# Kernel optimization log

Hardware: AMD Instinct MI355X
Metric: run time of the kernel (lower is better)

The kernel has to match this reference:

```python
"""Two-layer hybrid backbone for a diffusion / flow-matching generator over latent tokens.

The residual stream holds latent tokens x (BATCH, SEQ, D_MODEL) and context tokens ctx (BATCH, CTX_LEN, D_MODEL).
Both pass through the SAME layer weights. Latent tokens are modulated adaLN-style by SiLU(c) (c: (BATCH, D_MODEL));
context tokens by SiLU(c_ctx) (c_ctx: (D_MODEL,)) through the same per-layer linear map.
Even layers: one combined input projection feeding (A) multi-head latent attention (low-rank q / kv compression,
decoupled rotary key with 2-D axial rotary over the latent grid, QK-norm) and (B) a short gated depthwise
width-3 convolution; head-group outputs are concatenated into one output projection.
Odd layers: (C) Fourier token mixing: per channel group, real part of the orthonormal 2-D DFT over
(positions, group channels), followed by a linear map.
Every layer is followed by a dense SwiGLU FFN. Latent queries attend in one softmax to all latent keys plus all
context keys; context queries attend to context keys only; convolution and Fourier treat the two sequences separately.
Output: latent stream (BATCH, SEQ, D_MODEL).
"""
import jax, jax.numpy as jnp
from jax import lax

D_MODEL = 1024
BATCH = 2
SEQ = 8192
DEPTH = 2

GRID_W = 64
CTX_LEN = 256
N_EVEN = (DEPTH + 1) // 2
N_ODD = DEPTH // 2

MLA_HEADS = 8
QK_NOPE_DIM = 64
QK_ROPE_DIM = 32
QK_HEAD_DIM = QK_NOPE_DIM + QK_ROPE_DIM
V_HEAD_DIM = 64
Q_LORA_RANK = 384
KV_LORA_RANK = 256
QK_SCALE = QK_HEAD_DIM ** -0.5
ROPE_BASE = 10000.0
BLOCK_Q = 128
CONV_GROUPS = 8
CONV_GROUP_DIM = 64
CONV_DIM = CONV_GROUPS * CONV_GROUP_DIM
CONV_WIDTH = 3
CONV_OFFSET = Q_LORA_RANK + KV_LORA_RANK + QK_ROPE_DIM
IN_PROJ_DIM = CONV_OFFSET + 3 * CONV_DIM
MIX_OUT_DIM = MLA_HEADS * V_HEAD_DIM + CONV_DIM
FOURIER_GROUPS = 4
FOURIER_GROUP_DIM = D_MODEL // FOURIER_GROUPS
D_FF = ((8 * D_MODEL + 3 * 256 - 1) // (3 * 256)) * 256
EPS = 1e-6


def rmsnorm(x, g):
    xf = x.astype(jnp.float32)
    y = xf * lax.rsqrt(jnp.mean(xf * xf, axis=-1, keepdims=True) + EPS)
    return (y * g.astype(jnp.float32)).astype(x.dtype)


def axial_angles(T):
    rows = T // GRID_W
    row = jnp.broadcast_to(jnp.arange(rows)[:, None], (rows, GRID_W)).reshape(-1).astype(jnp.float32)
    col = jnp.broadcast_to(jnp.arange(GRID_W)[None, :], (rows, GRID_W)).reshape(-1).astype(jnp.float32)
    half = QK_ROPE_DIM // 2
    inv = 1.0 / (ROPE_BASE ** (jnp.arange(0, half, 2, dtype=jnp.float32) / half))
    return row[:, None] * inv, col[:, None] * inv


def rotate(x, ang):
    cos = jnp.cos(ang)[:, None, :].astype(x.dtype)
    sin = jnp.sin(ang)[:, None, :].astype(x.dtype)
    x1, x2 = jnp.split(x, 2, axis=-1)
    return jnp.concatenate([x1 * cos - x2 * sin, x2 * cos + x1 * sin], axis=-1)


def axial_rope(x, ang_row, ang_col):
    half = QK_ROPE_DIM // 2
    return jnp.concatenate([rotate(x[..., :half], ang_row), rotate(x[..., half:], ang_col)], axis=-1)


def mla_qkv(proj, q_norm_g, kv_norm_g, w_uq, w_ukv, q_gain, k_gain, angles):
    B, T, _ = proj.shape
    cq = proj[..., :Q_LORA_RANK]
    ckv = proj[..., Q_LORA_RANK:Q_LORA_RANK + KV_LORA_RANK]
    k_pe = proj[..., Q_LORA_RANK + KV_LORA_RANK:CONV_OFFSET]
    q = (rmsnorm(cq, q_norm_g) @ w_uq).reshape(B, T, MLA_HEADS, QK_HEAD_DIM)
    kv = (rmsnorm(ckv, kv_norm_g) @ w_ukv).reshape(B, T, MLA_HEADS, QK_NOPE_DIM + V_HEAD_DIM)
    k_nope, v = kv[..., :QK_NOPE_DIM], kv[..., QK_NOPE_DIM:]
    k = jnp.concatenate([k_nope, jnp.broadcast_to(k_pe[:, :, None, :], (B, T, MLA_HEADS, QK_ROPE_DIM))], axis=-1)
    q = rmsnorm(q, q_gain)
    k = rmsnorm(k, k_gain)
    if angles is not None:
        ang_row, ang_col = angles
        q = jnp.concatenate([q[..., :QK_NOPE_DIM], axial_rope(q[..., QK_NOPE_DIM:], ang_row, ang_col)], axis=-1)
        k = jnp.concatenate([k[..., :QK_NOPE_DIM], axial_rope(k[..., QK_NOPE_DIM:], ang_row, ang_col)], axis=-1)
    return q, k, v


def attend(q, k, v):
    s = jnp.einsum('bqhd,bkhd->bhqk', q, k, preferred_element_type=jnp.float32) * QK_SCALE
    p = jax.nn.softmax(s, axis=-1)
    return jnp.einsum('bhqk,bkhd->bqhd', p.astype(v.dtype), v)


def attend_blocked(q, k, v):
    B, S, H, D = q.shape
    nb = S // BLOCK_Q
    qb = q.reshape(B, nb, BLOCK_Q, H, D).transpose(1, 0, 2, 3, 4)
    ob = lax.map(lambda qi: attend(qi, k, v), qb)
    return ob.transpose(1, 0, 2, 3, 4).reshape(B, S, H * V_HEAD_DIM)


def short_conv(p, conv_w):
    b_gate, c_gate, u = jnp.split(p, 3, axis=-1)
    z = c_gate * u
    T = z.shape[1]
    zp = jnp.pad(z, ((0, 0), (1, 1), (0, 0)))
    y = zp[:, 0:T] * conv_w[0] + zp[:, 1:T + 1] * conv_w[1] + zp[:, 2:T + 2] * conv_w[2]
    return b_gate * y


def even_mixer(h_lat, h_ctx, w_in, q_norm_g, kv_norm_g, w_uq, w_ukv, q_gain, k_gain, conv_w, w_o, with_ctx_out):
    B, S, _ = h_lat.shape
    L = h_ctx.shape[1]
    p_lat = h_lat @ w_in
    p_ctx = h_ctx @ w_in
    q_l, k_l, v_l = mla_qkv(p_lat, q_norm_g, kv_norm_g, w_uq, w_ukv, q_gain, k_gain, axial_angles(S))
    q_c, k_c, v_c = mla_qkv(p_ctx, q_norm_g, kv_norm_g, w_uq, w_ukv, q_gain, k_gain, None)
    k_all = jnp.concatenate([k_l, k_c], axis=1)
    v_all = jnp.concatenate([v_l, v_c], axis=1)
    a_l = attend_blocked(q_l, k_all, v_all)
    s_l = short_conv(p_lat[..., CONV_OFFSET:], conv_w)
    out_l = jnp.concatenate([a_l, s_l], axis=-1) @ w_o
    if not with_ctx_out:
        return out_l, None
    a_c = attend(q_c, k_c, v_c).reshape(B, L, MLA_HEADS * V_HEAD_DIM)
    s_c = short_conv(p_ctx[..., CONV_OFFSET:], conv_w)
    out_c = jnp.concatenate([a_c, s_c], axis=-1) @ w_o
    return out_l, out_c


def fourier_mixer(h, w_f):
    B, T, _ = h.shape
    hg = h.astype(jnp.float32).reshape(B, T, FOURIER_GROUPS, FOURIER_GROUP_DIM)
    f = jnp.fft.fft2(hg, axes=(1, 3), norm="ortho").real
    return f.reshape(B, T, D_MODEL).astype(h.dtype) @ w_f


def swiglu(h, w1, w3, w2):
    return (jax.nn.silu(h @ w1) * (h @ w3)) @ w2


def ada(cvec, w, b):
    return jnp.split(jax.nn.silu(cvec) @ w + b, 6, axis=-1)


def setup_inputs(seed: int = 0) -> dict:
    key = jax.random.key(seed)
    ks = jax.random.split(key, 24)
    nrm = jax.random.normal
    f32 = jnp.float32
    D = D_MODEL
    return {
        "x": nrm(ks[0], (BATCH, SEQ, D), f32),
        "c": nrm(ks[1], (BATCH, D), f32),
        "ctx": nrm(ks[2], (BATCH, CTX_LEN, D), f32),
        "c_ctx": nrm(ks[3], (D,), f32),
        "ada_w": nrm(ks[4], (DEPTH, D, 6 * D), f32) * D ** -0.5,
        "ada_b": nrm(ks[5], (DEPTH, 6 * D), f32) * 0.01,
        "norm1_g": 1.0 + 0.02 * nrm(ks[6], (DEPTH, D), f32),
        "norm2_g": 1.0 + 0.02 * nrm(ks[7], (DEPTH, D), f32),
        "w_in": nrm(ks[8], (N_EVEN, D, IN_PROJ_DIM), f32) * D ** -0.5,
        "q_norm_g": 1.0 + 0.02 * nrm(ks[9], (N_EVEN, Q_LORA_RANK), f32),
        "kv_norm_g": 1.0 + 0.02 * nrm(ks[10], (N_EVEN, KV_LORA_RANK), f32),
        "w_uq": nrm(ks[11], (N_EVEN, Q_LORA_RANK, MLA_HEADS * QK_HEAD_DIM), f32) * Q_LORA_RANK ** -0.5,
        "w_ukv": nrm(ks[12], (N_EVEN, KV_LORA_RANK, MLA_HEADS * (QK_NOPE_DIM + V_HEAD_DIM)), f32) * KV_LORA_RANK ** -0.5,
        "q_gain": 1.0 + 0.02 * nrm(ks[13], (N_EVEN, QK_HEAD_DIM), f32),
        "k_gain": 1.0 + 0.02 * nrm(ks[14], (N_EVEN, QK_HEAD_DIM), f32),
        "conv_w": nrm(ks[15], (N_EVEN, CONV_WIDTH, CONV_DIM), f32) * CONV_WIDTH ** -0.5,
        "w_o": nrm(ks[16], (N_EVEN, MIX_OUT_DIM, D), f32) * MIX_OUT_DIM ** -0.5,
        "w_fourier": nrm(ks[17], (N_ODD, D, D), f32) * D ** -0.5,
        "ffn_w1": nrm(ks[18], (DEPTH, D, D_FF), f32) * D ** -0.5,
        "ffn_w3": nrm(ks[19], (DEPTH, D, D_FF), f32) * D ** -0.5,
        "ffn_w2": nrm(ks[20], (DEPTH, D_FF, D), f32) * D_FF ** -0.5,
    }


def reference(x, c, ctx, c_ctx, ada_w, ada_b, norm1_g, norm2_g, w_in, q_norm_g, kv_norm_g, w_uq, w_ukv,
              q_gain, k_gain, conv_w, w_o, w_fourier, ffn_w1, ffn_w3, ffn_w2):
    for i in range(DEPTH):
        last = i == DEPTH - 1
        j = i // 2
        sh1, sc1, g1, sh2, sc2, g2 = [m[:, None, :] for m in ada(c, ada_w[i], ada_b[i])]
        csh1, csc1, cg1, csh2, csc2, cg2 = ada(c_ctx, ada_w[i], ada_b[i])
        h_l = rmsnorm(x, norm1_g[i]) * (1 + sc1) + sh1
        if i % 2 == 0:
            h_c = rmsnorm(ctx, norm1_g[i]) * (1 + csc1) + csh1
            out_l, out_c = even_mixer(h_l, h_c, w_in[j], q_norm_g[j], kv_norm_g[j], w_uq[j], w_ukv[j],
                                      q_gain[j], k_gain[j], conv_w[j], w_o[j], not last)
        else:
            out_l = fourier_mixer(h_l, w_fourier[j])
            out_c = None
            if not last:
                h_c = rmsnorm(ctx, norm1_g[i]) * (1 + csc1) + csh1
                out_c = fourier_mixer(h_c, w_fourier[j])
        x = x + g1 * out_l
        x = x + g2 * swiglu(rmsnorm(x, norm2_g[i]) * (1 + sc2) + sh2, ffn_w1[i], ffn_w3[i], ffn_w2[i])
        if not last:
            ctx = ctx + cg1 * out_c
            ctx = ctx + cg2 * swiglu(rmsnorm(ctx, norm2_g[i]) * (1 + csc2) + csh2, ffn_w1[i], ffn_w3[i], ffn_w2[i])
    return x
```

## Files before the change

kernel.hip:

```cpp
#include <hip/hip_runtime.h>
#include <hip/hip_cooperative_groups.h>
#include <cstdio>
#include <cstdint>
namespace cg = cooperative_groups;
#ifndef PROBE_SYNC
#define PROBE_SYNC 1
#endif
#ifndef PROBE_ATTN
#define PROBE_ATTN 1
#endif
#ifndef PROBE_FFNUP
#define PROBE_FFNUP 1
#endif

#define LAS __attribute__((address_space(3)))
typedef unsigned short bf16_t;
typedef short bf16x8 __attribute__((ext_vector_type(8)));
typedef short s16x4 __attribute__((ext_vector_type(4)));
typedef float f32x4 __attribute__((ext_vector_type(4)));
typedef float f32x16 __attribute__((ext_vector_type(16)));
typedef unsigned u32x4 __attribute__((ext_vector_type(4)));
typedef unsigned u32x2 __attribute__((ext_vector_type(2)));
typedef float f32x2 __attribute__((ext_vector_type(2)));

// ... 167 lines not shown
#undef PG8_SCHED
}

typedef f32x4 Acc[2][2][4][2];
struct EpiBf16 {
    bf16_t* O; int ldc; int ncols;
    __device__ __forceinline__ void operator()(const Acc& acc, const Unit& u, int wr, int wc, int fr, int fq) const {
        const int row0 = u.pm * BM + wr * 64 + fr, col0 = u.pn * BM + wc * 32 + 8 * fq;
#pragma unroll
        for (int ai = 0; ai < 2; ++ai)
#pragma unroll
            for (int m = 0; m < 4; ++m) { bf16_t* rowp = O + (size_t)(row0 + ai * HALF + m * 16) * ldc + col0;
#pragma unroll
                for (int bj = 0; bj < 2; ++bj) { const f32x4 v0 = acc[ai][bj][m][0], v1 = acc[ai][bj][m][1];
                    u32x4 w; w.x = cvt_pk_bf16(v0[0], v0[1]); w.y = cvt_pk_bf16(v0[2], v0[3]); w.z = cvt_pk_bf16(v1[0], v1[1]); w.w = cvt_pk_bf16(v1[2], v1[3]);
                    if (col0 + bj * HALF < ncols) *(u32x4*)(rowp + bj * HALF) = w; } }
    }
};
__device__ __forceinline__ void ld8(const float* p, f32x4& a, f32x4& b) { a = *(const f32x4*)p; b = *(const f32x4*)(p + 4); }
__device__ __forceinline__ void ld8(const bf16_t* p, f32x4& a, f32x4& b) { const u32x4 w = *(const u32x4*)p; a = (f32x4){bflo(w.x), bfhi(w.x), bflo(w.y), bfhi(w.y)}; b = (f32x4){bflo(w.z), bfhi(w.z), bflo(w.w), bfhi(w.w)}; }
__device__ __forceinline__ void st8(float* p, const f32x4& a, const f32x4& b) { *(f32x4*)p = a; *(f32x4*)(p + 4) = b; }
__device__ __forceinline__ void st8(bf16_t* p, const f32x4& a, const f32x4& b) { u32x4 w; w.x = cvt_pk_bf16(a[0], a[1]); w.y = cvt_pk_bf16(a[2], a[3]); w.z = cvt_pk_bf16(b[0], b[1]); w.w = cvt_pk_bf16(b[2], b[3]); *(u32x4*)p = w; }
template <class TR, class TO> struct EpiResid {
    const TR* res; TO* out; const float* gate0; int gstride;
    __device__ __forceinline__ void operator()(const Acc& acc, const Unit& u, int wr, int wc, int fr, int fq) const {
        const int row0 = u.pm * BM + wr * 64 + fr, col0 = u.pn * BM + wc * 32 + 8 * fq;
        const float* gp = gate0 + (size_t)(u.pm >> 5) * gstride + col0;
        f32x4 g[2][2];
#pragma unroll
        for (int bj = 0; bj < 2; ++bj)
#pragma unroll
            for (int n = 0; n < 2; ++n) g[bj][n] = *(const f32x4*)(gp + bj * HALF + 4 * n);
#pragma unroll
        for (int ai = 0; ai < 2; ++ai)
#pragma unroll
            for (int m = 0; m < 4; ++m) { const size_t off = (size_t)(row0 + ai * HALF + m * 16) * 1024 + col0;
#pragma unroll
                for (int bj = 0; bj < 2; ++bj) { f32x4 r0, r1; ld8(res + off + bj * HALF, r0, r1);
                    st8(out + off + bj * HALF, r0 + g[bj][0] * acc[ai][bj][m][0], r1 + g[bj][1] * acc[ai][bj][m][1]); } }
    }
};
struct EpiSwiglu {
    bf16_t* H;
    __device__ __forceinline__ void operator()(const Acc& acc, const Unit& u, int wr, int wc, int fr, int fq) const {
        const int row0 = u.pm * BM + wr * 64 + fr, col0 = u.pn * HALF + wc * 32 + 8 * fq;
#pragma unroll
        for (int ai = 0; ai < 2; ++ai)
#pragma unroll
            for (int m = 0; m < 4; ++m) { bf16_t* rowp = H + (size_t)(row0 + ai * HALF + m * 16) * DFF + col0;
                f32x4 h0, h1;
#pragma unroll
                for (int j = 0; j < 4; ++j) { h0[j] = silu_f(acc[ai][0][m][0][j]) * acc[ai][1][m][0][j]; h1[j] = silu_f(acc[ai][0][m][1][j]) * acc[ai][1][m][1][j]; }
                u32x4 w; w.x = cvt_pk_bf16(h0[0], h0[1]); w.y = cvt_pk_bf16(h0[2], h0[3]); w.z = cvt_pk_bf16(h1[0], h1[1]); w.w = cvt_pk_bf16(h1[2], h1[3]);
                *(u32x4*)rowp = w; }
    }
};
struct EpiG1 {
    bf16_t* Z1;
    __device__ __forceinline__ void operator()(const Acc& acc, const Unit& u, int wr, int wc, int fr, int fq) const {
        const unsigned b = u.pn >> 5, q = u.pn & 31, ns0 = wc * 32 + 8 * fq;
        const unsigned j0 = u.pm * BM + wr * 64 + fr;
        const unsigned cs = j0 >> 10;
        bf16_t* base = Z1 + ((size_t)(b * 1024u) * 64u * 256u + (size_t)(2u * q) * 256u + cs * 128u + ns0);
#pragma unroll
        for (int ai = 0; ai < 2; ++ai)
#pragma unroll
            for (int m = 0; m < 4; ++m) { const unsigned ch = (j0 + ai * HALF + m * 16) & 1023u; bf16_t* rp = base + (size_t)ch * (64u * 256u);
#pragma unroll
                for (int bj = 0; bj < 2; ++bj) { const f32x4 v0 = acc[ai][bj][m][0], v1 = acc[ai][bj][m][1];
                    u32x4 w; w.x = cvt_pk_bf16(v0[0], v0[1]); w.y = cvt_pk_bf16(v0[2], v0[3]); w.z = cvt_pk_bf16(v1[0], v1[1]); w.w = cvt_pk_bf16(v1[2], v1[3]);
                    *(u32x4*)(rp + bj * 256) = w; }
                asm volatile("" ::: "memory"); }
    }
};
struct EpiG2 {
    bf16_t* G2;
    __device__ __forceinline__ void operator()(const Acc& acc, const Unit& u, int wr, int wc, int fr, int fq) const {
        const unsigned rho00 = u.pn * BM + wc * 32 + 8 * fq;
#pragma unroll
        for (int m = 0; m < 4; ++m) { const unsigned ka = wr * 64 + m * 16 + fr; const float kaf = (float)ka * (1.0f / 8192.0f);
#pragma unroll
            for (int bj = 0; bj < 2; ++bj) { const unsigned rho0 = rho00 + bj * HALF, bc = rho0 >> 6, nf0 = rho0 & 63u;
                bf16_t* dp = G2 + ((size_t)(bc * 128u + ka) * 128u + nf0);
#pragma unroll
                for (int n = 0; n < 2; ++n) { const f32x4 gr = acc[0][bj][m][n], gi = acc[1][bj][m][n]; f32x4 o_r, o_i;
#pragma unroll
                    for (int j = 0; j < 4; ++j) { const float rev = (float)(nf0 + 4 * n + j) * kaf; const float c = cos_rev(rev), s = sin_rev(rev);
                        o_r[j] = gr[j] * c + gi[j] * s; o_i[j] = gi[j] * c - gr[j] * s; }
                    u32x2 wre, wim; wre.x = cvt_pk_bf16(o_r[0], o_r[1]); wre.y = cvt_pk_bf16(o_r[2], o_r[3]); wim.x = cvt_pk_bf16(o_i[0], o_i[1]); wim.y = cvt_pk_bf16(o_i[2], o_i[3]);
                    *(u32x2*)(dp + 4 * n) = wre; *(u32x2*)(dp + 64 + 4 * n) = wim;
                    asm volatile("" ::: "memory"); } } }
    }
};
struct EpiG3 {
    bf16_t* out; const float* gate0; int gstride;
    __device__ __forceinline__ void operator()(const Acc& acc, const Unit& u, int wr, int wc, int fr, int fq) const {
        const int chblk = u.pn & 3, kag = (u.pn >> 2) & 31, b = u.pn >> 7, ch0 = chblk * 256 + wc * 32 + 8 * fq;
        const float* gp = gate0 + (size_t)b * gstride + ch0;
        f32x4 g[2][2];
#pragma unroll
        for (int bj = 0; bj < 2; ++bj)
#pragma unroll
            for (int n = 0; n < 2; ++n) g[bj][n] = *(const f32x4*)(gp + bj * HALF + 4 * n);
#pragma unroll
        for (int ai = 0; ai < 2; ++ai)
#pragma unroll
            for (int m = 0; m < 4; ++m) { const int r = ai * HALF + wr * 64 + m * 16 + fr, s = r >> 6, kb = r & 63;
                const size_t off = ((size_t)b * 8192 + 4 * kag + s + 128 * kb) * 1024 + ch0;
#pragma unroll
                for (int bj = 0; bj < 2; ++bj) { f32x4 r0, r1; ld8(out + off + bj * HALF, r0, r1);
                    st8(out + off + bj * HALF, r0 + g[bj][0] * acc[ai][bj][m][0], r1 + g[bj][1] * acc[ai][bj][m][1]); } }
    }
};
struct ProbWc {
    const char* WfT; const char* D; int K; unsigned rsA, rsB; size_t hsA, hsB;
    __device__ __forceinline__ const char* a_base(const Unit& u) const { return WfT + ((size_t)(u.pm & 3) * 256 * 1024 + (size_t)u.pn * 256) * 2; }
    __device__ __forceinline__ const char* b_base(const Unit& u) const { return D + (size_t)(u.pm >> 2) * 256 * 256 * 2; }
};
struct ProbG1 {
    const char* WcT; const char* XN; int K; unsigned rsA, rsB; size_t hsA, hsB;
    __device__ __forceinline__ const char* a_base(const Unit& u) const { return WcT + (size_t)u.pm * 256 * 1024 * 2; }
    __device__ __forceinline__ const char* b_base(const Unit& u) const { return XN + ((size_t)(u.pn >> 5) * 8192 + 2 * (u.pn & 31)) * 2048; }
};
struct ProbG3 {
    const char* W2d; const char* G2; int K; unsigned rsA, rsB; size_t hsA, hsB;
    __device__ __forceinline__ const char* a_base(const Unit&) const { return W2d; }
    __device__ __forceinline__ const char* b_base(const Unit& u) const { const int chblk = u.pn & 3, kag = (u.pn >> 2) & 31, b = u.pn >> 7;
        return G2 + (((size_t)(b * 1024 + chblk * 256) * 128 + 4 * kag) * 128) * 2; }
};
}

#define RLX_AGENT __ATOMIC_RELAXED, __HIP_MEMORY_SCOPE_AGENT
#define XB_TMO      128
#define XB_XCNT(j)  (256  + 64 * (j))
#define XB_XSUB(j)  (1280 + 64 * (j))
#define XB_XGEN(j)  (2304 + 64 * (j))
#define XB_TOP      3328
#define XB_TOPGEN   3392
#define XCD_BAR_WORDS 3456
#define XB_SPIN_CAP (1u << 18)

__device__ __forceinline__ unsigned xb_ld(unsigned* p)              { return __hip_atomic_load(p, __ATOMIC_RELAXED, __HIP_MEMORY_SCOPE_AGENT); }
__device__ __forceinline__ unsigned xb_add(unsigned* p, unsigned v) { return __hip_atomic_fetch_add(p, v, __ATOMIC_RELAXED, __HIP_MEMORY_SCOPE_AGENT); }
__device__ __forceinline__ unsigned xb_xcc_id() { return (unsigned)__builtin_amdgcn_s_getreg((3 << 11) | 20) & 0xFu; }
#define XB_SPIN(cond, bar) do { unsigned _sp = 0; while (cond) { __builtin_amdgcn_s_sleep(1); \
    if ((++_sp & 255u) == 0u) { if (xb_ld(&(bar)[XB_TMO])) break; if (_sp > XB_SPIN_CAP) { atomicAdd(&(bar)[XB_TMO], 1u); break; } } } } while (0)

struct XcdBarrier {
    unsigned* bar; unsigned x;
    volatile LAS unsigned* st;
};

__device__ __forceinline__ XcdBarrier xcd_barrier_post(unsigned* bar, volatile LAS unsigned* st) {
    XcdBarrier b; b.bar = bar; b.x = xb_xcc_id(); b.st = st;
    if (threadIdx.x == 0) (void)xb_add(&bar[XB_XCNT(b.x)], 1u);
    return b;
}
__device__ __forceinline__ void xcd_barrier_complete(unsigned* bar, unsigned x, unsigned& nloc, unsigned& nx) {
    const unsigned G = gridDim.x * gridDim.y * gridDim.z;
    unsigned sum, cnt, mine, sp = 0u;
    for (;;) {
        sum = 0u; cnt = 0u; mine = 0u;
#pragma unroll
        for (unsigned j = 0; j < 16; ++j) { const unsigned c = xb_ld(&bar[XB_XCNT(j)]); sum += c; cnt += (c > 0u) ? 1u : 0u; mine = (j == x) ? c : mine; }
        if (sum == G) break;
        __builtin_amdgcn_s_sleep(1);
        if ((++sp & 255u) == 0u) { if (xb_ld(&bar[XB_TMO])) break; if (sp > XB_SPIN_CAP) { atomicAdd(&bar[XB_TMO], 1u); break; } }
    }
    nloc = mine > 0u ? mine : 1u; nx = cnt > 0u ? cnt : 1u;
}

__device__ __forceinline__ void xcd_barrier(const XcdBarrier& b) {
    asm volatile("s_waitcnt vmcnt(0)" ::: "memory");
    __syncthreads();
// ... 12 lines not shown
            if (og + 1u == (tg + 1u) * nx) xb_add(&bar[XB_TOPGEN], 1u);
            else XB_SPIN(xb_ld(&bar[XB_TOPGEN]) == tg, bar);
            __builtin_amdgcn_fence(__ATOMIC_ACQUIRE, "agent");
            xb_add(&bar[XB_XGEN(b.x)], 1u);
            asm volatile("s_waitcnt vmcnt(0)" ::: "memory");
        } else {
            XB_SPIN(xb_ld(&bar[XB_XGEN(b.x)]) == gen, bar);
            __builtin_amdgcn_fence(__ATOMIC_ACQUIRE, "agent");
            asm volatile("s_waitcnt vmcnt(0)" ::: "memory");
        }
    }
    __syncthreads();
}
struct Args {
    const float* in[21]; float* out; unsigned char* ws;
};
constexpr int NWAVES = 8, NTHR = 512;
constexpr int LDS_BYTES = 147456;

__device__ __forceinline__ void ada_item(const Args& a, int item, LAS unsigned char* lds, int tid, int lane, int wave) {
    const int layer = item / 96, n0 = (item % 96) * 64;
    LAS float* sil = (LAS float*)lds; LAS float* red = sil + 3072;
    const float* c = a.in[1]; const float* cc = a.in[3];
    for (int i = tid; i < 3072; i += NTHR) { const int v = i >> 10, k = i & 1023; const float cv = (v < 2) ? c[v * 1024 + k] : cc[k]; sil[i] = cv / (1.0f + __expf(-cv)); }
    __syncthreads();
    const float* W = a.in[4] + (size_t)layer * 1024 * 6144 + n0 + lane;
    float a0 = 0.f, a1 = 0.f, a2 = 0.f; const int k0 = wave * 128;
#pragma unroll 8
    for (int kk = 0; kk < 128; ++kk) { const int k = k0 + kk; const float w = W[(size_t)k * 6144]; a0 += sil[k] * w; a1 += sil[1024 + k] * w; a2 += sil[2048 + k] * w; }
    red[(wave * 3 + 0) * 64 + lane] = a0; red[(wave * 3 + 1) * 64 + lane] = a1; red[(wave * 3 + 2) * 64 + lane] = a2;
    __syncthreads();
    if (tid < 192) { const int v = tid >> 6, l = tid & 63; float s = a.in[5][layer * 6144 + n0 + l];
#pragma unroll
        for (int w = 0; w < 8; ++w) s += red[(w * 3 + v) * 64 + l];
        ((float*)(a.ws + WS_MOD))[(layer * 3 + v) * 6144 + n0 + l] = s; }
    __syncthreads();
}
__device__ __forceinline__ void transpose_item(const float* W, int N, bf16_t* WT, int ldk, int k0, int n0, int drow0, LAS float* scr, int lane, const float* kscale = nullptr) {
#pragma unroll 8
    for (int i = 0; i < 32; ++i) { const int kk = 2 * i + (lane >> 5); float w = W[(size_t)(k0 + kk) * N + n0 + (lane & 31)]; if (kscale) w *= kscale[k0 + kk]; scr[kk * 33 + (lane & 31)] = w; }
    LDS_WAIT(); asm volatile("" ::: "memory");
    const int c = lane & 7;
#pragma unroll
    for (int j = 0; j < 4; ++j) { const int n = (lane >> 3) + 8 * j; const LAS float* s = scr + (8 * c) * 33 + n;
        u32x4 o; o.x = pk2(s[0 * 33], s[1 * 33]); o.y = pk2(s[2 * 33], s[3 * 33]); o.z = pk2(s[4 * 33], s[5 * 33]); o.w = pk2(s[6 * 33], s[7 * 33]);
        *(u32x4*)(WT + (size_t)(drow0 + n) * ldk + k0 + 8 * c) = o; }
    LDS_WAIT(); asm volatile("" ::: "memory");
}
__device__ __forceinline__ void p0_prologue(const Args& a, LAS unsigned char* lds, int tid, int lane, int wave) {
    asm volatile("" : "+v"(lane), "+v"(tid));
    unsigned char* ws = a.ws;
    if (blockIdx.x < 192) ada_item(a, blockIdx.x, lds, tid, lane, wave);
    LAS float* scr = (LAS float*)(lds + wave * 16384);
    const int gw = blockIdx.x * NWAVES + wave, NGW = gridDim.x * NWAVES;
    constexpr int I_IN = 16 * 69, I_UQ = 6 * 24, I_UKV = 4 * 32, I_O = 512, I_F = 512, I_13 = 16 * 88, I_2 = 44 * 32;
    constexpr int NITEMS = I_IN + I_UQ + I_UKV + I_O + I_F + 2 * (2 * I_13 + I_2);
    for (int it = gw; it < NITEMS; it += NGW) {
        int r = it;
        if (r < I_IN) { const int kb = r / 69, nb = r % 69; transpose_item(a.in[8], NIN, (bf16_t*)(ws + WS_WIN), 1024, 64 * kb, 32 * nb, 32 * nb, scr, lane); continue; } r -= I_IN;
        if (r < I_UQ) { const int kb = r / 24, nb = r % 24; transpose_item(a.in[11], 768, (bf16_t*)(ws + WS_WUQ), 384, 64 * kb, 32 * nb, 32 * nb, scr, lane, a.in[9]); continue; } r -= I_UQ;
        if (r < I_UKV) { const int kb = r / 32, nb = r % 32; transpose_item(a.in[12], 1024, (bf16_t*)(ws + WS_WUKV), 256, 64 * kb, 32 * nb, 32 * nb, scr, lane, a.in[10]); continue; } r -= I_UKV;
        if (r < I_O) { const int kb = r / 32, nb = r % 32; transpose_item(a.in[16], 1024, (bf16_t*)(ws + WS_WO), 1024, 64 * kb, 32 * nb, 32 * nb, scr, lane); continue; } r -= I_O;
        if (r < I_F) { const int kb = r / 32, nb = r % 32; transpose_item(a.in[17], 1024, (bf16_t*)(ws + WS_WF), 1024, 64 * kb, 32 * nb, 32 * nb, scr, lane); continue; } r -= I_F;
        const int layer = r / (2 * I_13 + I_2); r -= layer * (2 * I_13 + I_2);
        if (r < 2 * I_13) { const int s = r / I_13; r -= s * I_13; const int kb = r / 88, nb = r % 88, n0 = 32 * nb;
            transpose_item(a.in[s ? 19 : 18] + (size_t)layer * 1024 * DFF, DFF, (bf16_t*)(ws + WS_W13 + layer * W13_BYTES), 1024, 64 * kb, n0, 256 * (n0 >> 7) + 128 * s + (n0 & 127), scr, lane); continue; }
        r -= 2 * I_13;
        { const int kb = r / 32, nb = r % 32; transpose_item(a.in[20] + (size_t)layer * DFF * 1024, 1024, (bf16_t*)(ws + WS_W2 + layer * W2_BYTES), DFF, 64 * kb, 32 * nb, 32 * nb, scr, lane); }
    }
    const int gt = blockIdx.x * NTHR + tid, NGT = gridDim.x * NTHR;
    { unsigned* z = (unsigned*)(ws + WS_WIN + (size_t)NIN * 1024 * 2); for (int i = gt; i < 96 * 1024 / 2; i += NGT) z[i] = 0u; }
    { bf16_t* d = (bf16_t*)(ws + WS_D256);
      for (int i = gt; i < 131072; i += NGT) { const int cs = i >> 16, c = (i >> 8) & 255, cp = i & 255; const float rev = (float)((c * cp) & 255) * (1.0f / 256.0f);
          const float v = cs ? -sin_rev(rev) : cos_rev(rev); d[i] = (bf16_t)f2bf(v * 0.0625f); } }
    { bf16_t* d = (bf16_t*)(ws + WS_W1D);
      for (int i = gt; i < 65536; i += NGT) { const int row = i >> 8, col = i & 255, ro = row >> 7, ka = row & 127, ri = col >> 7, n = col & 127; const float rev = (float)((n * ka) & 127) * (1.0f / 128.0f);
          const float c = cos_rev(rev), s = sin_rev(rev); const float v = (ro == 0) ? (ri == 0 ? c : s) : (ri == 0 ? -s : c); d[i] = (bf16_t)f2bf(v * 0.08838834764831845f); } }
    { bf16_t* d = (bf16_t*)(ws + WS_W2D);
      for (int i = gt; i < 256 * 512; i += NGT) { const int row = i >> 9, col = i & 511, s = row >> 6, kb = row & 63, sp = col >> 7, ri = (col >> 6) & 1, n2 = col & 63; float v = 0.f;
          if (s == sp) { const float rev = (float)((n2 * kb) & 63) * (1.0f / 64.0f); v = (ri == 0 ? cos_rev(rev) : sin_rev(rev)) * 0.125f; }
          d[i] = (bf16_t)f2bf(v); } }
}

__device__ __forceinline__ void norm_row(const float* xrow, bf16_t* orow, const float* g, const float* sc, const float* sh, int lane) {
    const f32x4* xr = (const f32x4*)xrow + lane;
    f32x4 v[4]; float s = 0.f;
#pragma unroll
    for (int j = 0; j < 4; ++j) { v[j] = xr[64 * j]; s += (v[j].x * v[j].x + v[j].y * v[j].y) + (v[j].z * v[j].z + v[j].w * v[j].w); }
    const float rstd = rsqrtf(wave_sum(s) * (1.0f / 1024.0f) + EPS);
    u32x2* o8 = (u32x2*)orow + lane;
#pragma unroll
    for (int j = 0; j < 4; ++j) { const f32x4 gg = ((const f32x4*)g)[64 * j + lane], cc = ((const f32x4*)sc)[64 * j + lane], hh = ((const f32x4*)sh)[64 * j + lane];
        const f32x4 y = v[j] * rstd * gg * (cc + 1.0f) + hh; u32x2 w; w.x = pk2(y.x, y.y); w.y = pk2(y.z, y.w); o8[64 * j] = w; }
}
__device__ __forceinline__ void norm_pass(const float* src, int nrows, bf16_t* dst, const float* g, const float* mod, int sh_chunk, int vfixed, int lane, int wave) {
    asm volatile("" : "+v"(lane));
    const int gw = blockIdx.x * NWAVES + wave, NGW = gridDim.x * NWAVES;
    for (int r = gw; r < nrows; r += NGW) { const int v = vfixed >= 0 ? vfixed : (r >> 13); const float* mv = mod + v * 6144 + sh_chunk * 1024;
        norm_row(src + (size_t)r * 1024, dst + (size_t)r * 1024, g, mv + 1024, mv, lane); }
}

__device__ __forceinline__ void norm_pass_b(const bf16_t* src, int nrows, bf16_t* dst, const float* g, const float* mod, int sh_chunk, int lane, int wave) {
    asm volatile("" : "+v"(lane));
    const int gw = blockIdx.x * NWAVES + wave, NGW = gridDim.x * NWAVES;
#pragma unroll 1
    for (int b = 0; b < 2; ++b) {
        const float* mv = mod + b * 6144 + sh_chunk * 1024;
        f32x4 cg[4], cs[4];
#pragma unroll
        for (int j = 0; j < 4; ++j) { const int c = (j >> 1) * 512 + lane * 8 + (j & 1) * 4; const f32x4 gg = *(const f32x4*)(g + c), sc = *(const f32x4*)(mv + 1024 + c); cg[j] = gg * (sc + 1.0f); cs[j] = *(const f32x4*)(mv + c); }
        for (int r = b * 8192 + gw; r < (b + 1) * 8192 && r < nrows; r += NGW) {
            const bf16_t* xrow = src + (size_t)r * 1024; bf16_t* orow = dst + (size_t)r * 1024;
            f32x4 v[4]; pg8::ld8(xrow + lane * 8, v[0], v[1]); pg8::ld8(xrow + 512 + lane * 8, v[2], v[3]); float s = 0.f;
#pragma unroll
            for (int j = 0; j < 4; ++j) s += (v[j].x * v[j].x + v[j].y * v[j].y) + (v[j].z * v[j].z + v[j].w * v[j].w);
            const float rstd = rsqrtf(wave_sum(s) * (1.0f / 1024.0f) + EPS);
            pg8::st8(orow + lane * 8, v[0] * rstd * cg[0] + cs[0], v[1] * rstd * cg[1] + cs[1]);
            pg8::st8(orow + 512 + lane * 8, v[2] * rstd * cg[2] + cs[2], v[3] * rstd * cg[3] + cs[3]);
        }
    }
}

__device__ __forceinline__ float sumsq8(u32x4 c) { float s = 0.f;
#pragma unroll
    for (int i = 0; i < 4; ++i) { const float a = bflo(c[i]), b = bfhi(c[i]); s += a * a + b * b; } return s; }
__device__ __forceinline__ u32x4 scale8(u32x4 c, float r, const float* g) { const f32x4 g0 = *(const f32x4*)g, g1 = *(const f32x4*)(g + 4); u32x4 o;
    o.x = pk2(bflo(c.x) * r * g0.x, bfhi(c.x) * r * g0.y); o.y = pk2(bflo(c.y) * r * g0.z, bfhi(c.y) * r * g0.w);
    o.z = pk2(bflo(c.z) * r * g1.x, bfhi(c.z) * r * g1.y); o.w = pk2(bflo(c.w) * r * g1.z, bfhi(c.w) * r * g1.w); return o; }
__device__ __forceinline__ void conv_pass(const Args& a, int lane, int wave) {
    asm volatile("" : "+v"(lane));
    unsigned char* ws = a.ws;
    const bf16_t* P = (const bf16_t*)(ws + WS_B); bf16_t* MIX = (bf16_t*)(ws + WS_A);
    const float* cw = a.in[15];
    f32x4 w0[2], w1[2], w2[2];
#pragma unroll
    for (int i = 0; i < 2; ++i) { w0[i] = *(const f32x4*)(cw + 8 * lane + 4 * i); w1[i] = *(const f32x4*)(cw + 512 + 8 * lane + 4 * i); w2[i] = *(const f32x4*)(cw + 1024 + 8 * lane + 4 * i); }
    const int gw = blockIdx.x * NWAVES + wave, NGW = gridDim.x * NWAVES;
    for (int r = gw; r < ML; r += NGW) {
        const int t = r & (SEQ - 1);
        const bf16_t* cb = P + (size_t)r * PLD + 672 + 8 * lane;
        const u32x4 bg = *(const u32x4*)cb, cg0 = *(const u32x4*)(cb + 512), u0 = *(const u32x4*)(cb + 1024);
        u32x4 cgm = (u32x4){0u, 0u, 0u, 0u}, um = cgm, cgp = cgm, up = cgm;
        if (t > 0) { cgm = *(const u32x4*)(cb - PLD + 512); um = *(const u32x4*)(cb - PLD + 1024); }
        if (t < SEQ - 1) { cgp = *(const u32x4*)(cb + PLD + 512); up = *(const u32x4*)(cb + PLD + 1024); }
        u32x4 o;
#pragma unroll
        for (int i = 0; i < 4; ++i) {
            const float zl_m = bflo(cgm[i]) * bflo(um[i]), zh_m = bfhi(cgm[i]) * bfhi(um[i]);
            const float zl_0 = bflo(cg0[i]) * bflo(u0[i]), zh_0 = bfhi(cg0[i]) * bfhi(u0[i]);
            const float zl_p = bflo(cgp[i]) * bflo(up[i]), zh_p = bfhi(cgp[i]) * bfhi(up[i]);
            const int e = 2 * i;
            const float yl = zl_m * w0[e >> 2][e & 3] + zl_0 * w1[e >> 2][e & 3] + zl_p * w2[e >> 2][e & 3];
            const float yh = zh_m * w0[(e + 1) >> 2][(e + 1) & 3] + zh_0 * w1[(e + 1) >> 2][(e + 1) & 3] + zh_p * w2[(e + 1) >> 2][(e + 1) & 3];
            o[i] = pk2(bflo(bg[i]) * yl, bfhi(bg[i]) * yh);
        }
        *(u32x4*)(MIX + (size_t)r * 1024 + 512 + 8 * lane) = o;
    }
}

__device__ __forceinline__ void prep2_pass(const Args& a, LAS unsigned char* lds, int tid, int lane, int wave) {
    asm volatile("" : "+v"(lane), "+v"(tid));
    unsigned char* ws = a.ws;
    bf16_t* Q = (bf16_t*)(ws + WS_Q); const bf16_t* KV = (const bf16_t*)(ws + WS_KV); const bf16_t* P = (const bf16_t*)(ws + WS_B);
    LAS float* rkl = (LAS float*)(lds + 65536);
    bf16_t* Kf = (bf16_t*)(ws + WS_KF); bf16_t* Vt = (bf16_t*)(ws + WS_VT);
    const float* qgain = a.in[13]; const float* kgain = a.in[14];
    const int head = lane >> 3, sub = lane & 7;
    const float inv = __builtin_amdgcn_exp2f(-(float)sub * 1.6609640474436813f) * 0.15915494309189535f;
    float qgn[8], kgn[8], qgp[4], kgp[4];
#pragma unroll
    for (int e = 0; e < 8; ++e) { qgn[e] = qgain[8 * sub + e] * QSC; kgn[e] = kgain[8 * sub + e]; }
#pragma unroll
    for (int i = 0; i < 4; ++i) { qgp[i] = qgain[64 + sub + 8 * i] * QSC; kgp[i] = kgain[64 + sub + 8 * i]; }
    for (int blk = blockIdx.x; blk < MT / 64; blk += gridDim.x) {
        const int r0 = blk * 64; const bool latent = blk < 256;
        const int b = latent ? (blk >> 7) : ((blk - 256) >> 2);
        const int key0 = latent ? ((blk & 127) * 64) : (SEQ + ((blk - 256) & 3) * 64);
#pragma unroll
        for (int i = 0; i < 8; ++i) { const int id = tid + 512 * i, row = id >> 6, cc = id & 63, h = cc >> 3, part = cc & 7;
            const u32x4 v = *(const u32x4*)(KV + (size_t)(r0 + row) * 1024 + h * 128 + 64 + part * 8);
            *(LAS u32x4*)(lds + row * 1024 + cc * 16) = v; }
        for (int i = 0; i < 8; ++i) {
            const int r = r0 + 8 * wave + i, kl = 8 * wave + i;
            float cr = 1.f, sr = 0.f, ccol = 1.f, scol = 0.f;
            if (latent) { const int t = r & (SEQ - 1); const float ar = (float)(t >> 6) * inv, ac = (float)(t & 63) * inv;
                cr = cos_rev(ar - floorf(ar)); sr = sin_rev(ar - floorf(ar)); ccol = cos_rev(ac - floorf(ac)); scol = sin_rev(ac - floorf(ac)); }
            const bf16_t* prow = P + (size_t)r * PLD; const bf16_t* kpe = prow + 640;
            float rq, rkv;
            { const u32x4 c1 = *(const u32x4*)(prow + lane * 8); u32x4 c2 = (u32x4){0u, 0u, 0u, 0u}; if (lane < 16) c2 = *(const u32x4*)(prow + 512 + lane * 8);
              const float ss1 = sumsq8(c1), ss2 = sumsq8(c2);
              const float sq = wave_sum(lane < 48 ? ss1 : 0.f), skv = wave_sum((lane >= 48 ? ss1 : 0.f) + ss2);
              rq = rsqrtf(sq * (1.0f / 384.0f) + EPS); rkv = rsqrtf(skv * (1.0f / 256.0f) + EPS); if (lane == 0) rkl[kl] = rkv; }
            if (latent) {
                bf16_t* qp = Q + (size_t)r * 768 + head * 96;
                const u32x4 nv = *(const u32x4*)(qp + 8 * sub);
                float pe[4];
#pragma unroll
                for (int j = 0; j < 4; ++j) pe[j] = bf1(qp[64 + sub + 8 * j]) * rq;
                float ss = sumsq8(nv) * (rq * rq) + (pe[0] * pe[0] + pe[1] * pe[1]) + (pe[2] * pe[2] + pe[3] * pe[3]);
                ss += __shfl_xor(ss, 1); ss += __shfl_xor(ss, 2); ss += __shfl_xor(ss, 4);
                const float rs0 = rsqrtf(ss * (1.0f / 96.0f) + EPS), rs = rs0 * rq;
                u32x4 o; o.x = pk2(bflo(nv.x) * rs * qgn[0], bfhi(nv.x) * rs * qgn[1]); o.y = pk2(bflo(nv.y) * rs * qgn[2], bfhi(nv.y) * rs * qgn[3]);
                o.z = pk2(bflo(nv.z) * rs * qgn[4], bfhi(nv.z) * rs * qgn[5]); o.w = pk2(bflo(nv.w) * rs * qgn[6], bfhi(nv.w) * rs * qgn[7]);
                *(u32x4*)(qp + 8 * sub) = o;
                const float p0 = pe[0] * rs0 * qgp[0], p1 = pe[1] * rs0 * qgp[1], p2 = pe[2] * rs0 * qgp[2], p3 = pe[3] * rs0 * qgp[3];
                qp[64 + sub] = (bf16_t)f2bf(p0 * cr - p1 * sr); qp[72 + sub] = (bf16_t)f2bf(p1 * cr + p0 * sr);
                qp[80 + sub] = (bf16_t)f2bf(p2 * ccol - p3 * scol); qp[88 + sub] = (bf16_t)f2bf(p3 * ccol + p2 * scol);
            }
            {
                const u32x4 nv = *(const u32x4*)(KV + (size_t)r * 1024 + head * 128 + 8 * sub);
                float pe[4];
#pragma unroll
                for (int j = 0; j < 4; ++j) pe[j] = bf1(kpe[sub + 8 * j]);
                float ss = sumsq8(nv) * (rkv * rkv) + (pe[0] * pe[0] + pe[1] * pe[1]) + (pe[2] * pe[2] + pe[3] * pe[3]);
                ss += __shfl_xor(ss, 1); ss += __shfl_xor(ss, 2); ss += __shfl_xor(ss, 4);
                const float rs0 = rsqrtf(ss * (1.0f / 96.0f) + EPS), rs = rs0 * rkv;
                bf16_t* kp = Kf + ((size_t)(b * NH + head) * NKEY + key0 + kl) * DQK;
                u32x4 o; o.x = pk2(bflo(nv.x) * rs * kgn[0], bfhi(nv.x) * rs * kgn[1]); o.y = pk2(bflo(nv.y) * rs * kgn[2], bfhi(nv.y) * rs * kgn[3]);
                o.z = pk2(bflo(nv.z) * rs * kgn[4], bfhi(nv.z) * rs * kgn[5]); o.w = pk2(bflo(nv.w) * rs * kgn[6], bfhi(nv.w) * rs * kgn[7]);
                *(u32x4*)(kp + 8 * sub) = o;
                const float p0 = pe[0] * rs0 * kgp[0], p1 = pe[1] * rs0 * kgp[1], p2 = pe[2] * rs0 * kgp[2], p3 = pe[3] * rs0 * kgp[3];
                kp[64 + sub] = (bf16_t)f2bf(p0 * cr - p1 * sr); kp[72 + sub] = (bf16_t)f2bf(p1 * cr + p0 * sr);
                kp[80 + sub] = (bf16_t)f2bf(p2 * ccol - p3 * scol); kp[88 + sub] = (bf16_t)f2bf(p3 * ccol + p2 * scol);
            }
        }
        __syncthreads();
        { const int h = tid >> 6, d = tid & 63; bf16_t* vp = Vt + ((size_t)(b * NH + h) * 64 + d) * NKEY + key0;
#pragma unroll
          for (int i = 0; i < 8; ++i) { float e[8];
#pragma unroll
              for (int k = 0; k < 8; ++k) e[k] = bf1(*(const LAS unsigned short*)(lds + (8 * i + k) * 1024 + tid * 2)) * rkl[8 * i + k];
              u32x4 o; o.x = pk2(e[0], e[1]); o.y = pk2(e[2], e[3]); o.z = pk2(e[4], e[5]); o.w = pk2(e[6], e[7]);
              *(u32x4*)(vp + 8 * i) = o; } }
        __syncthreads();
    }
}

__device__ __forceinline__ float attn_rowmax(const f32x16& p0, const f32x16& p1) {
    float a = __builtin_fmaxf(__builtin_fmaxf(p0[0], p0[1]), p1[0]), b = __builtin_fmaxf(__builtin_fmaxf(p0[2], p0[3]), p1[1]);
    a = __builtin_fmaxf(__builtin_fmaxf(a, p1[2]), p1[3]);
#pragma unroll
    for (int r = 4; r < 16; r += 4) { a = __builtin_fmaxf(__builtin_fmaxf(a, p0[r]), p0[r + 1]); b = __builtin_fmaxf(__builtin_fmaxf(b, p0[r + 2]), p0[r + 3]);
        a = __builtin_fmaxf(__builtin_fmaxf(a, p1[r]), p1[r + 1]); b = __builtin_fmaxf(__builtin_fmaxf(b, p1[r + 2]), p1[r + 3]); }
    const float mx = __builtin_fmaxf(a, b);
    auto rr = __builtin_amdgcn_permlane32_swap(__float_as_uint(mx), __float_as_uint(mx), false, false);
    return __builtin_fmaxf(__uint_as_float(rr[0]), __uint_as_float(rr[1]));
}
__device__ __forceinline__ void attn_phase(const Args& a, LAS unsigned char* lds, int tid, int lane, int wid) {
    asm volatile("" : "+v"(lane), "+v"(tid));
    unsigned char* ws = a.ws;
    const bf16_t* Q = (const bf16_t*)(ws + WS_Q); const char* Kf = (const char*)(ws + WS_KF); const char* Vt = (const char*)(ws + WS_VT); bf16_t* MIX = (bf16_t*)(ws + WS_A);
    constexpr int NS = 4, KSLOT = 13312, VBASE = NS * KSLOT, VSLOT = 8192, NT = NKEY / 64;
    constexpr float THR = 8.0f;
    const int q = lane & 31, hi = lane >> 5;
    const int xcd = blockIdx.x & 7, l = blockIdx.x >> 3;
    const unsigned lds0 = (unsigned)(size_t)lds;
    unsigned koff[2];
#pragma unroll
    for (int i = 0; i < 2; ++i) { const int p = 64 * (wid + 8 * i) + lane, row = p / 13, c = p % 13, r31 = row & 31;
        const int key = (row & 32) + ((r31 & 19) | ((r31 & 4) << 1) | ((r31 & 8) >> 1)); koff[i] = (unsigned)(key * 192 + (c < 12 ? c : 11) * 16); }
    const bool k2 = wid < 5;
    unsigned voffv; { const int d = 8 * wid + (lane >> 3), cp = lane & 7, c = cp ^ ((d >> 1) & 7); voffv = (unsigned)(d * (NKEY * 2) + c * 16); }
    const unsigned kdst0 = lds0 + (unsigned)wid * 1024u, kdst1 = lds0 + (unsigned)(wid + 8) * 1024u, vdst = lds0 + VBASE + (unsigned)wid * 1024u;
    const int kro = q * 208 + hi * 16;
    int vro[4];
#pragma unroll
    for (int s = 0; s < 4; ++s) vro[s] = VBASE + q * 128 + (((2 * s + hi) ^ ((q >> 1) & 7)) * 16);
#define DMA_K(tile, slot) do { const char* kb_ = Kh + (size_t)(tile) * (64 * 192); pg8::glds16s(kb_, koff[0], kdst0 + (slot) * KSLOT); if (k2) pg8::glds16s(kb_, koff[1], kdst1 + (slot) * KSLOT); } while (0)
#define DMA_V(tile, slot) pg8::glds16s(Vh + (size_t)(tile) * 128, voffv, vdst + (slot) * VSLOT)
#define SBAR() __builtin_amdgcn_sched_barrier(0)
#define EXP2(P, R) do { P[R] = __builtin_amdgcn_exp2f(P[R]); P[R + 1] = __builtin_amdgcn_exp2f(P[R + 1]); rs2 += (f32x2){P[R], P[R + 1]}; } while (0)
#define PKP(P, B) __builtin_bit_cast(bf16x8, (u32x4){cvt_pk_bf16(P[B], P[B + 1]), cvt_pk_bf16(P[B + 2], P[B + 3]), cvt_pk_bf16(P[B + 4], P[B + 5]), cvt_pk_bf16(P[B + 6], P[B + 7])})
    for (int it = 0; it < 2; ++it) {
        const int bh = 2 * xcd + it, b = bh >> 3, h = bh & 7, qb = l;
        const size_t qrow = (size_t)b * SEQ + qb * 256 + wid * 32 + q;
        const char* Kh = Kf + (size_t)bh * NKEY * 192; const char* Vh = Vt + (size_t)bh * 64 * NKEY * 2;
        DMA_K(0, 0); DMA_K(1, 1); DMA_V(0, 0); DMA_K(2, 2); DMA_V(1, 1); DMA_K(3, 3); DMA_V(2, 2);
        bf16x8 qf[6];
#pragma unroll
        for (int d0 = 0; d0 < 6; ++d0) qf[d0] = *(const bf16x8*)(Q + qrow * 768 + h * 96 + d0 * 16 + hi * 8);
        asm volatile("s_waitcnt vmcnt(0) lgkmcnt(0)\n\ts_barrier" ::: "memory");
        f32x16 pc0 = {}, pc1 = {};
#pragma unroll
        for (int d0 = 0; d0 < 6; ++d0) {
            const bf16x8 a0 = *(const LAS bf16x8*)(lds + kro + d0 * 32), a1 = *(const LAS bf16x8*)(lds + kro + 32 * 208 + d0 * 32);
            pc0 = __builtin_amdgcn_mfma_f32_32x32x16_bf16(a0, qf[d0], pc0, 0, 0, 0); pc1 = __builtin_amdgcn_mfma_f32_32x32x16_bf16(a1, qf[d0], pc1, 0, 0, 0);
        }
        float m = attn_rowmax(pc0, pc1), lsum = 0.f;
#pragma unroll
        for (int r = 0; r < 16; ++r) { pc0[r] -= m; pc1[r] -= m; }
        f32x16 o0 = {}, o1 = {};
        f32x2 rs2 = (f32x2){0.f, 0.f};
        f32x16 negm;
#pragma unroll
        for (int r = 0; r < 16; ++r) negm[r] = -m;
        asm volatile("" : "+v"(negm));
        asm volatile("s_waitcnt lgkmcnt(0)\n\ts_barrier" ::: "memory");
#define ATT_ITER(PC0, PC1, PN0, PN1, T) do { \
            { const int tk_ = ((T) + 4 < NT) ? (T) + 4 : NT - 1, tv_ = ((T) + 3 < NT) ? (T) + 3 : NT - 1; DMA_K(tk_, (T) & 3); DMA_V(tv_, ((T) + 3) & 3); } \
            const LAS unsigned char* kn = lds + (((T) + 1) & 3) * KSLOT + kro; \
            bf16x8 kfa[6], kfb[6]; \
            _Pragma("unroll") for (int d0 = 0; d0 < 3; ++d0) { kfa[2 * d0] = *(const LAS bf16x8*)(kn + d0 * 32); kfa[2 * d0 + 1] = *(const LAS bf16x8*)(kn + 32 * 208 + d0 * 32); } \
            SBAR(); \
            PN0 = __builtin_amdgcn_mfma_f32_32x32x16_bf16(kfa[0], qf[0], negm, 0, 0, 0); EXP2(PC0, 0); SBAR(); \
            _Pragma("unroll") for (int d0 = 3; d0 < 6; ++d0) { kfb[2 * (d0 - 3)] = *(const LAS bf16x8*)(kn + d0 * 32); kfb[2 * (d0 - 3) + 1] = *(const LAS bf16x8*)(kn + 32 * 208 + d0 * 32); } \
            SBAR(); \
            PN1 = __builtin_amdgcn_mfma_f32_32x32x16_bf16(kfa[1], qf[0], negm, 0, 0, 0); EXP2(PC0, 2); SBAR(); \
            PN0 = __builtin_amdgcn_mfma_f32_32x32x16_bf16(kfa[2], qf[1], PN0, 0, 0, 0); EXP2(PC0, 4); EXP2(PC0, 6); SBAR(); \
            PN1 = __builtin_amdgcn_mfma_f32_32x32x16_bf16(kfa[3], qf[1], PN1, 0, 0, 0); EXP2(PC0, 8); SBAR(); \
            PN0 = __builtin_amdgcn_mfma_f32_32x32x16_bf16(kfa[4], qf[2], PN0, 0, 0, 0); EXP2(PC0, 10); EXP2(PC0, 12); SBAR(); \
            PN1 = __builtin_amdgcn_mfma_f32_32x32x16_bf16(kfa[5], qf[2], PN1, 0, 0, 0); EXP2(PC0, 14); SBAR(); \
            const LAS unsigned char* vb = lds + ((T) & 3) * VSLOT; \
            bf16x8 va[8]; \
            _Pragma("unroll") for (int s = 0; s < 4; ++s) { va[2 * s] = *(const LAS bf16x8*)(vb + vro[s]); va[2 * s + 1] = *(const LAS bf16x8*)(vb + vro[s] + 32 * 128); } \
            SBAR(); \
            PN0 = __builtin_amdgcn_mfma_f32_32x32x16_bf16(kfb[0], qf[3], PN0, 0, 0, 0); EXP2(PC1, 0); EXP2(PC1, 2); SBAR(); \
            PN1 = __builtin_amdgcn_mfma_f32_32x32x16_bf16(kfb[1], qf[3], PN1, 0, 0, 0); EXP2(PC1, 4); SBAR(); \
            PN0 = __builtin_amdgcn_mfma_f32_32x32x16_bf16(kfb[2], qf[4], PN0, 0, 0, 0); EXP2(PC1, 6); EXP2(PC1, 8); SBAR(); \
            PN1 = __builtin_amdgcn_mfma_f32_32x32x16_bf16(kfb[3], qf[4], PN1, 0, 0, 0); EXP2(PC1, 10); SBAR(); \
            PN0 = __builtin_amdgcn_mfma_f32_32x32x16_bf16(kfb[4], qf[5], PN0, 0, 0, 0); EXP2(PC1, 12); SBAR(); \
            PN1 = __builtin_amdgcn_mfma_f32_32x32x16_bf16(kfb[5], qf[5], PN1, 0, 0, 0); EXP2(PC1, 14); SBAR(); \
            { const bf16x8 pb0 = PKP(PC0, 0); \
              o0 = __builtin_amdgcn_mfma_f32_32x32x16_bf16(va[0], pb0, o0, 0, 0, 0); o1 = __builtin_amdgcn_mfma_f32_32x32x16_bf16(va[1], pb0, o1, 0, 0, 0); \
              const bf16x8 pb1 = PKP(PC0, 8); \
              o0 = __builtin_amdgcn_mfma_f32_32x32x16_bf16(va[2], pb1, o0, 0, 0, 0); o1 = __builtin_amdgcn_mfma_f32_32x32x16_bf16(va[3], pb1, o1, 0, 0, 0); \
              const bf16x8 pb2 = PKP(PC1, 0); \
              o0 = __builtin_amdgcn_mfma_f32_32x32x16_bf16(va[4], pb2, o0, 0, 0, 0); o1 = __builtin_amdgcn_mfma_f32_32x32x16_bf16(va[5], pb2, o1, 0, 0, 0); \
              const bf16x8 pb3 = PKP(PC1, 8); \
              o0 = __builtin_amdgcn_mfma_f32_32x32x16_bf16(va[6], pb3, o0, 0, 0, 0); o1 = __builtin_amdgcn_mfma_f32_32x32x16_bf16(va[7], pb3, o1, 0, 0, 0); } \
            if (k2) asm volatile("s_waitcnt vmcnt(6) lgkmcnt(0)\n\ts_barrier" ::: "memory"); \
            else asm volatile("s_waitcnt vmcnt(4) lgkmcnt(0)\n\ts_barrier" ::: "memory"); \
        } while (0)
        f32x16 pd0, pd1;
        static_assert(NT % 2 == 0, "two tiles per loop trip");
        for (int t = 0; t < NT; t += 2) {
            ATT_ITER(pc0, pc1, pd0, pd1, t);
            ATT_ITER(pd0, pd1, pc0, pc1, t + 1);
        }
#undef ATT_ITER
        lsum += rs2.x + rs2.y;
        const float lt = lsum + __shfl_xor(lsum, 32); const float il = 1.0f / lt;
        bf16_t* op = MIX + qrow * 1024 + h * 64 + 4 * hi;
#pragma unroll
        for (int g = 0; g < 4; ++g) {
            u32x2 w0, w1; w0.x = cvt_pk_bf16(o0[4 * g] * il, o0[4 * g + 1] * il); w0.y = cvt_pk_bf16(o0[4 * g + 2] * il, o0[4 * g + 3] * il);
            w1.x = cvt_pk_bf16(o1[4 * g] * il, o1[4 * g + 1] * il); w1.y = cvt_pk_bf16(o1[4 * g + 2] * il, o1[4 * g + 3] * il);
            *(u32x2*)(op + 8 * g) = w0; *(u32x2*)(op + 32 + 8 * g) = w1;
        }
        asm volatile("s_waitcnt vmcnt(0) lgkmcnt(0)\n\ts_barrier" ::: "memory");
    }
#undef DMA_K
#undef DMA_V
#undef SBAR
// ... 99 lines not shown
```

Before: 1.309 ms.

## Vectorize G2 stores, hoist norm modulation, shrink KV prep blocks, drop sched barriers

The Fourier G2 epilogue now packs both halves into single 8-element stores instead of two 4-element stores. norm_pass is restructured per batch so gain times (1+scale) and shift are computed once and reused, with rows loaded and stored through 8-wide vector helpers. The KV/rope preparation loop processes 16-row blocks instead of 64, giving more blocks for parallelism at the cost of more loop overhead. The attention loop's scheduling barriers are turned into no-ops, leaving instruction interleaving to the compiler, which may help or hurt MFMA/exp overlap.

```diff
diff --git a/kernel.hip b/kernel.hip
--- a/kernel.hip
+++ b/kernel.hip
@@ -273,14 +273,14 @@
 #pragma unroll
             for (int bj = 0; bj < 2; ++bj) { const unsigned rho0 = rho00 + bj * HALF, bc = rho0 >> 6, nf0 = rho0 & 63u;
                 bf16_t* dp = G2 + ((size_t)(bc * 128u + ka) * 128u + nf0);
-#pragma unroll
-                for (int n = 0; n < 2; ++n) { const f32x4 gr = acc[0][bj][m][n], gi = acc[1][bj][m][n]; f32x4 o_r, o_i;
+                f32x4 o_r[2], o_i[2];
+#pragma unroll
+                for (int n = 0; n < 2; ++n) { const f32x4 gr = acc[0][bj][m][n], gi = acc[1][bj][m][n];
 #pragma unroll
                     for (int j = 0; j < 4; ++j) { const float rev = (float)(nf0 + 4 * n + j) * kaf; const float c = cos_rev(rev), s = sin_rev(rev);
-                        o_r[j] = gr[j] * c + gi[j] * s; o_i[j] = gi[j] * c - gr[j] * s; }
-                    u32x2 wre, wim; wre.x = cvt_pk_bf16(o_r[0], o_r[1]); wre.y = cvt_pk_bf16(o_r[2], o_r[3]); wim.x = cvt_pk_bf16(o_i[0], o_i[1]); wim.y = cvt_pk_bf16(o_i[2], o_i[3]);
-                    *(u32x2*)(dp + 4 * n) = wre; *(u32x2*)(dp + 64 + 4 * n) = wim;
-                    asm volatile("" ::: "memory"); } } }
+                        o_r[n][j] = gr[j] * c + gi[j] * s; o_i[n][j] = gi[j] * c - gr[j] * s; } }
+                st8(dp, o_r[0], o_r[1]); st8(dp + 64, o_i[0], o_i[1]);
+                asm volatile("" ::: "memory"); } }
     }
 };
 struct EpiG3 {
@@ -459,24 +459,28 @@
           d[i] = (bf16_t)f2bf(v); } }
 }
 
-__device__ __forceinline__ void norm_row(const float* xrow, bf16_t* orow, const float* g, const float* sc, const float* sh, int lane) {
-    const f32x4* xr = (const f32x4*)xrow + lane;
-    f32x4 v[4]; float s = 0.f;
-#pragma unroll
-    for (int j = 0; j < 4; ++j) { v[j] = xr[64 * j]; s += (v[j].x * v[j].x + v[j].y * v[j].y) + (v[j].z * v[j].z + v[j].w * v[j].w); }
-    const float rstd = rsqrtf(wave_sum(s) * (1.0f / 1024.0f) + EPS);
-    u32x2* o8 = (u32x2*)orow + lane;
-#pragma unroll
-    for (int j = 0; j < 4; ++j) { const f32x4 gg = ((const f32x4*)g)[64 * j + lane], cc = ((const f32x4*)sc)[64 * j + lane], hh = ((const f32x4*)sh)[64 * j + lane];
-        const f32x4 y = v[j] * rstd * gg * (cc + 1.0f) + hh; u32x2 w; w.x = pk2(y.x, y.y); w.y = pk2(y.z, y.w); o8[64 * j] = w; }
-}
 __device__ __forceinline__ void norm_pass(const float* src, int nrows, bf16_t* dst, const float* g, const float* mod, int sh_chunk, int vfixed, int lane, int wave) {
     asm volatile("" : "+v"(lane));
     const int gw = blockIdx.x * NWAVES + wave, NGW = gridDim.x * NWAVES;
-    for (int r = gw; r < nrows; r += NGW) { const int v = vfixed >= 0 ? vfixed : (r >> 13); const float* mv = mod + v * 6144 + sh_chunk * 1024;
-        norm_row(src + (size_t)r * 1024, dst + (size_t)r * 1024, g, mv + 1024, mv, lane); }
-}
-
+    const int nb = vfixed >= 0 ? 1 : 2;
+#pragma unroll 1
+    for (int b = 0; b < nb; ++b) {
+        const int v = vfixed >= 0 ? vfixed : b; const float* mv = mod + v * 6144 + sh_chunk * 1024;
+        f32x4 cg[4], cs[4];
+#pragma unroll
+        for (int j = 0; j < 4; ++j) { const int c = (j >> 1) * 512 + lane * 8 + (j & 1) * 4; const f32x4 gg = *(const f32x4*)(g + c), sc = *(const f32x4*)(mv + 1024 + c); cg[j] = gg * (sc + 1.0f); cs[j] = *(const f32x4*)(mv + c); }
+        const int rlo = vfixed >= 0 ? 0 : b * 8192, rhi = vfixed >= 0 ? nrows : (b + 1) * 8192;
+        for (int r = rlo + gw; r < rhi && r < nrows; r += NGW) {
+            const float* xrow = src + (size_t)r * 1024; bf16_t* orow = dst + (size_t)r * 1024;
+            f32x4 x[4]; pg8::ld8(xrow + lane * 8, x[0], x[1]); pg8::ld8(xrow + 512 + lane * 8, x[2], x[3]); float s = 0.f;
+#pragma unroll
+            for (int j = 0; j < 4; ++j) s += (x[j].x * x[j].x + x[j].y * x[j].y) + (x[j].z * x[j].z + x[j].w * x[j].w);
+            const float rstd = rsqrtf(wave_sum(s) * (1.0f / 1024.0f) + EPS);
+            pg8::st8(orow + lane * 8, x[0] * rstd * cg[0] + cs[0], x[1] * rstd * cg[1] + cs[1]);
+            pg8::st8(orow + 512 + lane * 8, x[2] * rstd * cg[2] + cs[2], x[3] * rstd * cg[3] + cs[3]);
+        }
+    }
+}
 __device__ __forceinline__ void norm_pass_b(const bf16_t* src, int nrows, bf16_t* dst, const float* g, const float* mod, int sh_chunk, int lane, int wave) {
     asm volatile("" : "+v"(lane));
     const int gw = blockIdx.x * NWAVES + wave, NGW = gridDim.x * NWAVES;
@@ -549,16 +553,17 @@
     for (int e = 0; e < 8; ++e) { qgn[e] = qgain[8 * sub + e] * QSC; kgn[e] = kgain[8 * sub + e]; }
 #pragma unroll
     for (int i = 0; i < 4; ++i) { qgp[i] = qgain[64 + sub + 8 * i] * QSC; kgp[i] = kgain[64 + sub + 8 * i]; }
-    for (int blk = blockIdx.x; blk < MT / 64; blk += gridDim.x) {
-        const int r0 = blk * 64; const bool latent = blk < 256;
-        const int b = latent ? (blk >> 7) : ((blk - 256) >> 2);
-        const int key0 = latent ? ((blk & 127) * 64) : (SEQ + ((blk - 256) & 3) * 64);
-#pragma unroll
-        for (int i = 0; i < 8; ++i) { const int id = tid + 512 * i, row = id >> 6, cc = id & 63, h = cc >> 3, part = cc & 7;
+    constexpr int PB = 16, RW = PB / 8;
+    for (int blk = blockIdx.x; blk < MT / PB; blk += gridDim.x) {
+        const int r0 = blk * PB; const bool latent = blk < ML / PB;
+        const int b = latent ? (blk / (SEQ / PB)) : ((blk - ML / PB) / (256 / PB));
+        const int key0 = latent ? ((blk % (SEQ / PB)) * PB) : (SEQ + ((blk - ML / PB) % (256 / PB)) * PB);
+#pragma unroll
+        for (int i = 0; i < PB / 8; ++i) { const int id = tid + 512 * i, row = id >> 6, cc = id & 63, h = cc >> 3, part = cc & 7;
             const u32x4 v = *(const u32x4*)(KV + (size_t)(r0 + row) * 1024 + h * 128 + 64 + part * 8);
             *(LAS u32x4*)(lds + row * 1024 + cc * 16) = v; }
-        for (int i = 0; i < 8; ++i) {
-            const int r = r0 + 8 * wave + i, kl = 8 * wave + i;
+        for (int i = 0; i < RW; ++i) {
+            const int r = r0 + RW * wave + i, kl = RW * wave + i;
             float cr = 1.f, sr = 0.f, ccol = 1.f, scol = 0.f;
             if (latent) { const int t = r & (SEQ - 1); const float ar = (float)(t >> 6) * inv, ac = (float)(t & 63) * inv;
                 cr = cos_rev(ar - floorf(ar)); sr = sin_rev(ar - floorf(ar)); ccol = cos_rev(ac - floorf(ac)); scol = sin_rev(ac - floorf(ac)); }
@@ -604,7 +609,7 @@
         __syncthreads();
         { const int h = tid >> 6, d = tid & 63; bf16_t* vp = Vt + ((size_t)(b * NH + h) * 64 + d) * NKEY + key0;
 #pragma unroll
-          for (int i = 0; i < 8; ++i) { float e[8];
+          for (int i = 0; i < PB / 8; ++i) { float e[8];
 #pragma unroll
               for (int k = 0; k < 8; ++k) e[k] = bf1(*(const LAS unsigned short*)(lds + (8 * i + k) * 1024 + tid * 2)) * rkl[8 * i + k];
               u32x4 o; o.x = pk2(e[0], e[1]); o.y = pk2(e[2], e[3]); o.z = pk2(e[4], e[5]); o.w = pk2(e[6], e[7]);
@@ -645,7 +650,7 @@
     for (int s = 0; s < 4; ++s) vro[s] = VBASE + q * 128 + (((2 * s + hi) ^ ((q >> 1) & 7)) * 16);
 #define DMA_K(tile, slot) do { const char* kb_ = Kh + (size_t)(tile) * (64 * 192); pg8::glds16s(kb_, koff[0], kdst0 + (slot) * KSLOT); if (k2) pg8::glds16s(kb_, koff[1], kdst1 + (slot) * KSLOT); } while (0)
 #define DMA_V(tile, slot) pg8::glds16s(Vh + (size_t)(tile) * 128, voffv, vdst + (slot) * VSLOT)
-#define SBAR() __builtin_amdgcn_sched_barrier(0)
+#define SBAR() do {} while (0)
 #define EXP2(P, R) do { P[R] = __builtin_amdgcn_exp2f(P[R]); P[R + 1] = __builtin_amdgcn_exp2f(P[R + 1]); rs2 += (f32x2){P[R], P[R + 1]}; } while (0)
 #define PKP(P, B) __builtin_bit_cast(bf16x8, (u32x4){cvt_pk_bf16(P[B], P[B + 1]), cvt_pk_bf16(P[B + 2], P[B + 3]), cvt_pk_bf16(P[B + 4], P[B + 5]), cvt_pk_bf16(P[B + 6], P[B + 7])})
     for (int it = 0; it < 2; ++it) {
```

Measured after the change: 1.296 ms. No clear change (-1.1%).
